# Optimization experiments

Hardware: AMD Instinct MI355X
Metric: run time of the kernel (lower is better)

## Reference

```python
import jax, jax.numpy as jnp
from jax import lax
import numpy as np

D_MODEL = 1024
BATCH = 8
SEQ = 8192
DEPTH = 1

GRID_W = 64
CTX_LEN = 256

NA_HEADS = 8
NA_HEAD_DIM = 64
NA_WIN_ROWS = 8
NA_WIN_COLS = 16
NA_WIDTH = NA_HEADS * NA_HEAD_DIM

GLA_HEADS = 4
GLA_KEY_DIM = 64
GLA_VAL_DIM = 128
GLA_QK_WIDTH = GLA_HEADS * GLA_KEY_DIM
GLA_V_WIDTH = GLA_HEADS * GLA_VAL_DIM
GLA_GATE_RANK = 16
GLA_GATE_TAU = 16.0
GLA_CHUNK = 64

MIX_WIDTH = NA_WIDTH + GLA_V_WIDTH
IN_SPLITS = (NA_WIDTH, NA_WIDTH, NA_WIDTH, GLA_QK_WIDTH, GLA_QK_WIDTH,
             GLA_V_WIDTH, GLA_V_WIDTH, GLA_GATE_RANK, GLA_GATE_RANK)
IN_WIDTH = 3 * NA_WIDTH + 2 * GLA_QK_WIDTH + 2 * GLA_V_WIDTH + 2 * GLA_GATE_RANK

FFN_HIDDEN = ((8 * D_MODEL + 3 * 256 - 1) // (3 * 256)) * 256
ROPE_BASE = 10000.0
NORM_EPS = 1e-6


def rmsnorm(x, g):
    xf = x.astype(jnp.float32)
    y = xf * lax.rsqrt(jnp.mean(xf * xf, axis=-1, keepdims=True) + NORM_EPS)
    return (y * g.astype(jnp.float32)).astype(x.dtype)


def modulate(x, shift, scale):
    return x * (1 + scale) + shift


def ada_mod(cond, w_mod, b_mod):
    return jnp.split(jax.nn.silu(cond) @ w_mod + b_mod, 6, axis=-1)


def split_proj(p):
    offs = [int(o) for o in np.cumsum(IN_SPLITS)[:-1]]
    return jnp.split(p, offs, axis=-1)


def to_heads(t, n_heads):
    b, l, _ = t.shape
    return t.reshape(b, l, n_heads, -1).transpose(0, 2, 1, 3)


def from_heads(t):
    b, h, l, d = t.shape
    return t.transpose(0, 2, 1, 3).reshape(b, l, h * d)


def rope_1d(x, pos):
    half = x.shape[-1] // 2
    inv = ROPE_BASE ** (-jnp.arange(half, dtype=jnp.float32) / half)
    ang = pos.astype(jnp.float32)[:, None] * inv[None, :]
    cos, sin = jnp.cos(ang).astype(x.dtype), jnp.sin(ang).astype(x.dtype)
    x1, x2 = x[..., :half], x[..., half:]
    return jnp.concatenate([x1 * cos - x2 * sin, x1 * sin + x2 * cos], axis=-1)


def axial_rope(x):
    l = x.shape[2]
    t = jnp.arange(l)
    half = x.shape[-1] // 2
    return jnp.concatenate([rope_1d(x[..., :half], t // GRID_W),
                            rope_1d(x[..., half:], t % GRID_W)], axis=-1)


def neighbourhood_attention(q, k, v, k_ctx, v_ctx, rpb):
    b, h, l, dh = q.shape
    rows = l // GRID_W
    kr = min(NA_WIN_ROWS, rows)
    kw = NA_WIN_COLS
    grid = lambda t: t.reshape(b, h, rows, GRID_W, dh)
    qg, kg, vg = grid(q * dh ** -0.5), grid(k), grid(v)
    cols = np.arange(GRID_W)
    col_start = np.clip(cols - kw // 2, 0, GRID_W - kw)
    col_idx = col_start[:, None] + np.arange(kw)[None, :]
    col_off = col_idx - cols[:, None] + (kw - 1)
    rpb_cols = rpb[:, :, col_off]

    def one_row(r):
        rs = jnp.clip(r - kr // 2, 0, rows - kr)
        q_r = lax.dynamic_index_in_dim(qg, r, axis=2, keepdims=False)
        k_band = lax.dynamic_slice_in_dim(kg, rs, kr, axis=2)
        v_band = lax.dynamic_slice_in_dim(vg, rs, kr, axis=2)
        k_win = k_band[:, :, :, col_idx]
        v_win = v_band[:, :, :, col_idx]
        row_off = rs + jnp.arange(kr) - r + (NA_WIN_ROWS - 1)
        bias = jnp.take(rpb_cols, row_off, axis=1).transpose(0, 2, 1, 3)
        s_loc = (jnp.einsum('bhcd,bhrcwd->bhcrw', q_r, k_win).astype(jnp.float32)
                 + bias[None].astype(jnp.float32))
        s_ctx = jnp.einsum('bhcd,bhnd->bhcn', q_r, k_ctx).astype(jnp.float32)
        s = jnp.concatenate([s_loc.reshape(b, h, GRID_W, kr * kw), s_ctx], axis=-1)
        p = jax.nn.softmax(s, axis=-1).astype(v.dtype)
        p_loc = p[..., :kr * kw].reshape(b, h, GRID_W, kr, kw)
        p_ctx = p[..., kr * kw:]
        return (jnp.einsum('bhcrw,bhrcwd->bhcd', p_loc, v_win)
                + jnp.einsum('bhcn,bhnd->bhcd', p_ctx, v_ctx))

    out = lax.map(one_row, jnp.arange(rows))
    return out.transpose(1, 2, 0, 3, 4).reshape(b, h, l, dh)


def ctx_self_attention(q, k, v):
    s = jnp.einsum('bhqd,bhkd->bhqk', q * q.shape[-1] ** -0.5, k).astype(jnp.float32)
    return jnp.einsum('bhqk,bhkd->bhqd', jax.nn.softmax(s, axis=-1).astype(v.dtype), v)


def gla_chunked(q, k, v, logg, s0):
    b_, h, l, _ = q.shape
    dv = v.shape[-1]
    n = l // GLA_CHUNK
    ch = lambda t: t.astype(jnp.float32).reshape(b_, h, n, GLA_CHUNK, t.shape[-1])
    q, k, v, logg = ch(q), ch(k), ch(v), ch(logg)
    bcum = jnp.cumsum(logg, axis=3)
    b_end = bcum[:, :, :, -1:, :]
    q_dec = q * jnp.exp(bcum)
    k_inv = k * jnp.exp(-bcum)
    k_end = k * jnp.exp(b_end - bcum)
    lower = jnp.tril(jnp.ones((GLA_CHUNK, GLA_CHUNK), dtype=bool))
    attn = jnp.where(lower, jnp.einsum('bhncd,bhnsd->bhncs', q_dec, k_inv), 0.0)
    o_intra = jnp.einsum('bhncs,bhnse->bhnce', attn, v)
    kv_chunk = jnp.einsum('bhncd,bhnce->bhnde', k_end, v)
    decay = jnp.exp(b_end[:, :, :, 0, :])

    def step(s, inp):
        d, kv = inp
        return d[..., None] * s + kv, s

    _, s_prev = lax.scan(step, s0.astype(jnp.float32),
                         (jnp.moveaxis(decay, 2, 0), jnp.moveaxis(kv_chunk, 2, 0)))
    s_prev = jnp.moveaxis(s_prev, 0, 2)
    o_inter = jnp.einsum('bhncd,bhnde->bhnce', q_dec, s_prev)
    return (o_intra + o_inter).reshape(b_, h, l, dv)


def gla_final_state(k, v, logg):
    k, v, logg = k.astype(jnp.float32), v.astype(jnp.float32), logg.astype(jnp.float32)
    bcum = jnp.cumsum(logg, axis=2)
    return jnp.einsum('bhtd,bhte->bhde', k * jnp.exp(bcum[:, :, -1:] - bcum), v)


def gla_output(o, r, gain):
    o = o * lax.rsqrt(jnp.mean(o * o, axis=-1, keepdims=True) + NORM_EPS)
    y = from_heads(o) * gain.astype(jnp.float32) * jax.nn.silu(r.astype(jnp.float32))
    return y.astype(r.dtype)


def project(h, w_in, wa2_f, ba_f, wa2_b, ba_b):
    na_q, na_k, na_v, gq, gk, gv, gr, af, ab = split_proj(h @ w_in)
    logf = jax.nn.log_sigmoid((af @ wa2_f + ba_f).astype(jnp.float32)) / GLA_GATE_TAU
    logb = jax.nn.log_sigmoid((ab @ wa2_b + ba_b).astype(jnp.float32)) / GLA_GATE_TAU
    return (to_heads(na_q, NA_HEADS), to_heads(na_k, NA_HEADS), to_heads(na_v, NA_HEADS),
            to_heads(gq, GLA_HEADS), to_heads(gk, GLA_HEADS), to_heads(gv, GLA_HEADS), gr,
            to_heads(logf, GLA_HEADS), to_heads(logb, GLA_HEADS))


def mixer(h, hc, w_in, na_rpb, wa2_f, ba_f, wa2_b, ba_b, gla_norm, w_out, with_ctx_out):
    nq, nk, nv, gq, gk, gv, gr, lf, lb = project(h, w_in, wa2_f, ba_f, wa2_b, ba_b)
    cnq, cnk, cnv, cgq, cgk, cgv, cgr, clf, clb = project(hc, w_in, wa2_f, ba_f, wa2_b, ba_b)
    flip = lambda t: jnp.flip(t, axis=2)
    na_out = from_heads(neighbourhood_attention(nq, nk, nv, cnk, cnv, na_rpb))
    gq = axial_rope(gq) * GLA_KEY_DIM ** -0.5
    gk = axial_rope(gk)
    s_f = gla_final_state(cgk, cgv, clf)
    s_b = gla_final_state(flip(cgk), flip(cgv), flip(clb))
    o = (gla_chunked(gq, gk, gv, lf, s_f)
         + flip(gla_chunked(flip(gq), flip(gk), flip(gv), flip(lb), s_b)))
    gla_out = gla_output(o, gr, gla_norm)
    y = jnp.concatenate([na_out, gla_out.astype(na_out.dtype)], axis=-1) @ w_out
    if not with_ctx_out:
        return y, None
    cgq = cgq * GLA_KEY_DIM ** -0.5
    zero = jnp.zeros_like(s_f)
    co = (gla_chunked(cgq, cgk, cgv, clf, zero)
          + flip(gla_chunked(flip(cgq), flip(cgk), flip(cgv), flip(clb), zero)))
    na_c = from_heads(ctx_self_attention(cnq, cnk, cnv))
    yc = jnp.concatenate([na_c, gla_output(co, cgr, gla_norm).astype(na_c.dtype)], axis=-1) @ w_out
    return y, yc


def swiglu(h, w_gate_up, w_down):
    g, u = jnp.split(h @ w_gate_up, 2, axis=-1)
    return (jax.nn.silu(g) * u) @ w_down


def setup_inputs(seed: int = 0) -> dict:
    key = jax.random.key(seed)
    ks = jax.random.split(key, 20)
    nrm = lambda k, shape, scale: jax.random.normal(k, shape, jnp.float32) * scale
    gain = lambda k, width: 1.0 + nrm(k, (DEPTH, width), 0.05)
    return {
        "x": nrm(ks[0], (BATCH, SEQ, D_MODEL), 1.0),
        "c": nrm(ks[1], (BATCH, D_MODEL), 1.0),
        "ctx": nrm(ks[2], (BATCH, CTX_LEN, D_MODEL), 1.0),
        "c_ctx": nrm(ks[3], (D_MODEL,), 1.0),
        "w_mod": nrm(ks[4], (DEPTH, D_MODEL, 6 * D_MODEL), 0.5 * D_MODEL ** -0.5),
        "b_mod": nrm(ks[5], (DEPTH, 6 * D_MODEL), 0.02),
        "norm_pre_mix": gain(ks[6], D_MODEL),
        "norm_post_mix": gain(ks[7], D_MODEL),
        "norm_pre_ffn": gain(ks[8], D_MODEL),
        "norm_post_ffn": gain(ks[9], D_MODEL),
        "w_in": nrm(ks[10], (DEPTH, D_MODEL, IN_WIDTH), D_MODEL ** -0.5),
        "na_rpb": nrm(ks[11], (DEPTH, NA_HEADS, 2 * NA_WIN_ROWS - 1, 2 * NA_WIN_COLS - 1), 0.1),
        "gla_wa2_f": nrm(ks[12], (DEPTH, GLA_GATE_RANK, GLA_QK_WIDTH), GLA_GATE_RANK ** -0.5),
        "gla_ba_f": nrm(ks[13], (DEPTH, GLA_QK_WIDTH), 0.1),
        "gla_wa2_b": nrm(ks[14], (DEPTH, GLA_GATE_RANK, GLA_QK_WIDTH), GLA_GATE_RANK ** -0.5),
        "gla_ba_b": nrm(ks[15], (DEPTH, GLA_QK_WIDTH), 0.1),
        "gla_norm": gain(ks[16], GLA_V_WIDTH),
        "w_out": nrm(ks[17], (DEPTH, MIX_WIDTH, D_MODEL), MIX_WIDTH ** -0.5),
        "w_gate_up": nrm(ks[18], (DEPTH, D_MODEL, 2 * FFN_HIDDEN), D_MODEL ** -0.5),
        "w_down": nrm(ks[19], (DEPTH, FFN_HIDDEN, D_MODEL), FFN_HIDDEN ** -0.5),
    }


def reference(x, c, ctx, c_ctx, w_mod, b_mod, norm_pre_mix, norm_post_mix, norm_pre_ffn,
              norm_post_ffn, w_in, na_rpb, gla_wa2_f, gla_ba_f, gla_wa2_b, gla_ba_b,
              gla_norm, w_out, w_gate_up, w_down):
    for i in range(DEPTH):
        last = i == DEPTH - 1
        sh1, sc1, gt1, sh2, sc2, gt2 = [m[:, None, :] for m in ada_mod(c, w_mod[i], b_mod[i])]
        csh1, csc1, cgt1, csh2, csc2, cgt2 = ada_mod(c_ctx, w_mod[i], b_mod[i])
        h = modulate(rmsnorm(x, norm_pre_mix[i]), sh1, sc1)
        hc = modulate(rmsnorm(ctx, norm_pre_mix[i]), csh1, csc1)
        y, yc = mixer(h, hc, w_in[i], na_rpb[i], gla_wa2_f[i], gla_ba_f[i], gla_wa2_b[i],
                      gla_ba_b[i], gla_norm[i], w_out[i], not last)
        x = x + gt1 * rmsnorm(y, norm_post_mix[i])
        h = modulate(rmsnorm(x, norm_pre_ffn[i]), sh2, sc2)
        x = x + gt2 * rmsnorm(swiglu(h, w_gate_up[i], w_down[i]), norm_post_ffn[i])
        if not last:
            ctx = ctx + cgt1 * rmsnorm(yc, norm_post_mix[i])
            hc = modulate(rmsnorm(ctx, norm_pre_ffn[i]), csh2, csc2)
            ctx = ctx + cgt2 * rmsnorm(swiglu(hc, w_gate_up[i], w_down[i]), norm_post_ffn[i])
    return x
```

## Files before the change

### kernel.hip

```cpp
#include <hip/hip_runtime.h>
#include <hip/hip_cooperative_groups.h>
#include <cstdio>
#include <cstdint>
namespace cg = cooperative_groups;

#ifndef MK_PER_PHASE
#define MK_PER_PHASE 0
#endif
#ifndef MK_REP_PHASE
#define MK_REP_PHASE -1
#endif
#ifndef MK_CG_SEAMS
#define MK_CG_SEAMS 0
#endif

namespace pg8 {
#define PG8_LAS __attribute__((address_space(3)))
typedef unsigned short bf16_t;
typedef short bf16x8 __attribute__((ext_vector_type(8)));
typedef float f32x4 __attribute__((ext_vector_type(4)));
typedef unsigned u32x4 __attribute__((ext_vector_type(4)));
constexpr int BM = 256, BK = 64, HALF = 128, HTB = HALF * BK * 2, STAGE_BYTES = 8 * HTB, NXCD = 8, WGM = 8;

__host__ __device__ __forceinline__ int lds_byte(int r, int c) { const int st = (r >> 4) * 2 + (c >> 5), rr = r & 15, cc = c & 31, ob = rr * 64 + cc * 2; return st * 1024 + (ob ^ (((ob >> 9) & 1) << 5)); }
// ... 391 lines not shown
    int curb = -1; f32x4 cA[4], cB[4];
#pragma unroll
    for (int j = 0; j < 4; ++j) { cA[j] = (f32x4){0.f, 0.f, 0.f, 0.f}; cB[j] = cA[j]; }
    for (int row0 = gw; row0 < MTOT; row0 += 2 * NGW) {
        const int nr = (row0 + NGW < MTOT) ? 2 : 1;
        f32x4 v[2][4];
#pragma unroll
        for (int q = 0; q < 2; ++q) { const int row = (q < nr) ? row0 + q * NGW : row0; const float* src = row < MLAT ? F.x + (size_t)row * DM : F.ctx + (size_t)(row - MLAT) * DM;
#pragma unroll
            for (int j = 0; j < 4; ++j) v[q][j] = __builtin_nontemporal_load((const f32x4*)src + F.lane + 64 * j); }
#pragma unroll
        for (int q = 0; q < 2; ++q) { if (q < nr) { const int row = row0 + q * NGW; const int b = row < MLAT ? (row >> 13) : 8; float ss = 0.f;
#pragma unroll
            for (int j = 0; j < 4; ++j) ss += (v[q][j][0] * v[q][j][0] + v[q][j][1] * v[q][j][1]) + (v[q][j][2] * v[q][j][2] + v[q][j][3] * v[q][j][3]);
            if (b != curb) { curb = b;
#pragma unroll
                for (int j = 0; j < 4; ++j) { const int col = 4 * (F.lane + 64 * j); const f32x4 g = *(const f32x4*)(F.g_pre_mix + col), sh = *(const f32x4*)(F.MOD + b * NMOD + col), sc = *(const f32x4*)(F.MOD + b * NMOD + DM + col);
                    cA[j] = g * (sc + 1.0f); cB[j] = sh; } }
            const float rstd = 1.0f / sqrtf(wave_sum(ss) * (1.0f / DM) + EPS);
#pragma unroll
            for (int j = 0; j < 4; ++j) { const f32x4 o = v[q][j] * rstd * cA[j] + cB[j]; u32x2 w; w.x = pk2(o[0], o[1]); w.y = pk2(o[2], o[3]); *(u32x2*)(F.H + (size_t)row * DM + 4 * (F.lane + 64 * j)) = w; } } }
    }
    float* scr = (float*)(F.lds + F.wave * 16384);
    constexpr int I_MAIN = 16 * 65, I_V = 16 * 32, I_OUT = 16 * 32, I_GU = 16 * 176, I_DOWN = 44 * 32, NITEMS = I_MAIN + I_V + I_OUT + I_GU + I_DOWN;
    for (int it = gw; it < NITEMS; it += NGW) {
        int r = it;
        if (r < I_MAIN) { const int kb = r / 65, nb = r % 65, dr = nb * 32; const int sc = dr < 1024 ? dr : (dr < 1536 ? dr + 512 : dr + 1024); transpose_item(F.w_in, 3104, kb * 64, sc, F.WMAIN, DM, dr, scr, F.lane); continue; } r -= I_MAIN;
        if (r < I_V) { const int kb = r / 32, nb = r % 32, dr = nb * 32; const int sc = dr < 512 ? dr + 1024 : dr + 1536; transpose_item(F.w_in, 3104, kb * 64, sc, F.WV, DM, dr, scr, F.lane); continue; } r -= I_V;
        if (r < I_OUT) { const int kb = r / 32, nb = r % 32; transpose_item(F.w_out, DM, kb * 64, nb * 32, F.WOUT, DM, nb * 32, scr, F.lane); continue; } r -= I_OUT;
        if (r < I_GU) { const int kb = r / 176, nb = r % 176, dr = nb * 32, pn = dr >> 8, jj = dr & 255; const int sc = jj < 128 ? 128 * pn + jj : FFN + 128 * pn + (jj - 128); transpose_item(F.w_gu, 2 * FFN, kb * 64, sc, F.WGU, DM, dr, scr, F.lane); continue; } r -= I_GU;
        { const int kb = r / 32, nb = r % 32; transpose_item(F.w_down, DM, kb * 64, nb * 32, F.WDOWN, FFN, nb * 32, scr, F.lane); }
    }
    for (int i = blockIdx.x * NTHREADS + F.tid; i < 224 * 1024 / 8; i += F.G * NTHREADS) *((u32x4*)(F.WMAIN + (size_t)2080 * DM) + i) = (u32x4){0u, 0u, 0u, 0u};
}

struct RopeCS { f32x4 c0, c1, s0, s1; };
__device__ __forceinline__ void rope_cs_issue(const float* rope, int dc, int posr, int posc, RopeCS& R) {
    const int pos = (dc >> 2) ? posc : posr, i0 = 8 * (dc & 1);
    R.c0 = *(const f32x4*)(rope + pos * 16 + i0); R.c1 = *(const f32x4*)(rope + pos * 16 + i0 + 4); R.s0 = *(const f32x4*)(rope + 2048 + pos * 16 + i0); R.s1 = *(const f32x4*)(rope + 2048 + pos * 16 + i0 + 4);
}
__device__ __forceinline__ int rope_partner(int dc) { return ((dc & 3) < 2) ? dc + 2 : dc - 2; }
__device__ __forceinline__ void rope_apply(const u32x4 mine, const u32x4 part, const RopeCS& R, int dc, bool do_rope, float (&o)[8]) {
    float a[8]; unpack8(mine, a);
    if (!do_rope) {
#pragma unroll
        for (int j = 0; j < 8; ++j) o[j] = a[j];
        return; }
    float p[8]; unpack8(part, p);
    const bool first = (dc & 3) < 2;
    const float cs[8] = {R.c0[0], R.c0[1], R.c0[2], R.c0[3], R.c1[0], R.c1[1], R.c1[2], R.c1[3]}, sn[8] = {R.s0[0], R.s0[1], R.s0[2], R.s0[3], R.s1[0], R.s1[1], R.s1[2], R.s1[3]};
#pragma unroll
    for (int j = 0; j < 8; ++j) o[j] = first ? (a[j] * cs[j] - p[j] * sn[j]) : (p[j] * sn[j] + a[j] * cs[j]);
}
constexpr int AS16 = 40;
__device__ __forceinline__ void gate_mfma(const bf16* as16, int half, int dirofs, const bf16x8 wb, float ba, int lane, float (&lg)[8]) {
    const int i = lane & 15, fq = lane >> 4, kap = 8 * (i >> 2) + (i & 3);
    const bf16x8 zero = (bf16x8){0, 0, 0, 0, 0, 0, 0, 0};
    bf16x8 a0 = *(const bf16x8*)(as16 + (32 * half + kap) * AS16 + dirofs + 8 * (fq & 1));
    bf16x8 a1 = *(const bf16x8*)(as16 + (32 * half + kap + 4) * AS16 + dirofs + 8 * (fq & 1));
    if (fq >= 2) { a0 = zero; a1 = zero; }
    const f32x4 z0 = __builtin_amdgcn_mfma_f32_16x16x32_bf16(a0, wb, (f32x4){0.f, 0.f, 0.f, 0.f}, 0, 0, 0), z1 = __builtin_amdgcn_mfma_f32_16x16x32_bf16(a1, wb, (f32x4){0.f, 0.f, 0.f, 0.f}, 0, 0, 0);
#pragma unroll
    for (int r = 0; r < 4; ++r) { lg[r] = logsig16(z0[r] + ba); lg[4 + r] = logsig16(z1[r] + ba); }
}
__device__ __forceinline__ void stage_gate_weights(const Frame& F, u32x4* WB, float* BAS) {
    for (int e = F.tid; e < 2048; e += NTHREADS) { const int ln = e & 63, dt = (e >> 6) & 3, dirh = e >> 8, fq = ln >> 4, dd = ln & 15; const float* wa = (dirh >> 2) ? F.wa2_b : F.wa2_f; const int hh = dirh & 3;
        u32x4 v = (u32x4){0u, 0u, 0u, 0u};
        if (fq < 2) { float t[8];
#pragma unroll
            for (int jj = 0; jj < 8; ++jj) t[jj] = wa[(8 * fq + jj) * 256 + hh * 64 + 16 * dt + dd];
            v.x = pk2(t[0], t[1]); v.y = pk2(t[2], t[3]); v.z = pk2(t[4], t[5]); v.w = pk2(t[6], t[7]); }
        WB[e] = v; }
    { const int dh = F.tid >> 6, dd = F.tid & 63; BAS[F.tid] = ((dh >> 2) ? F.ba_b : F.ba_f)[(dh & 3) * 64 + dd]; }
}

__device__ __forceinline__ void ph3_gla_kv(const Frame& F) {
    float* KF = (float*)F.lds;
    bf16* ASb = (bf16*)(KF + 64 * 68);
    float* STF = (float*)(ASb + 64 * AS16);
    float* STB = STF + 512;
    bf16* KETF = (bf16*)(STB + 512);
    bf16* KETB = KETF + 64 * 72;
    u32x4* WB = (u32x4*)(KETB + 64 * 72);
    float* BAS = (float*)(WB + 2048);
    const int tid = F.tid, lane = F.lane, w = F.wave;
    stage_gate_weights(F, WB, BAS);
    __syncthreads();
    const int c = tid >> 3, dc = tid & 7, pdc = rope_partner(dc), fr = lane & 15, fq = lane >> 4;
    auto geom = [&](int it, int& h, int& ch, int& tok0, bool& isctx, size_t& itf, size_t& itb) {
        const int n = it % NCH, bh = it / NCH; h = bh & 3; const int b = bh >> 2;
        isctx = n < 4; ch = isctx ? n : n - 4;
        tok0 = isctx ? MLAT + b * CTXL + 64 * ch : b * SEQ + 64 * ch;
        const int nb = isctx ? 3 - n : 4 + (127 - ch);
        itf = (size_t)(bh * 2) * NCH + n; itb = (size_t)(bh * 2 + 1) * NCH + nb;
    };
    u32x4 pkm, pkp, paw; RopeCS pcs; bf16x8 pbv[2];
    auto issue_a = [&](int it) { int h, ch, tok0; bool isctx; size_t itf, itb; geom(it, h, ch, tok0, isctx, itf, itb);
        pkm = *(const u32x4*)(F.P1 + p1_off(tok0 + c, CGK + h * 64 + 8 * dc)); pkp = *(const u32x4*)(F.P1 + p1_off(tok0 + c, CGK + h * 64 + 8 * pdc)); paw = *(const u32x4*)(F.P1 + p1_off(tok0 + c, CAF + 8 * (dc & 3)));
        rope_cs_issue(F.ROPE, dc, ch, c, pcs); };
    auto issue_c = [&](int it) { int h, ch, tok0; bool isctx; size_t itf, itb; geom(it, h, ch, tok0, isctx, itf, itb);
        pbv[0] = *(const bf16x8*)(F.VT + vt_off(512 + h * 128 + 16 * w + fr, tok0 + 8 * fq)); pbv[1] = *(const bf16x8*)(F.VT + vt_off(512 + h * 128 + 16 * w + fr, tok0 + 32 + 8 * fq)); };
    const int NIT = 32 * NCH;
    if ((int)blockIdx.x < NIT) { issue_a(blockIdx.x); issue_c(blockIdx.x); }
    for (int it = blockIdx.x; it < NIT; it += F.G) {
        int h, ch, tok0; bool isctx; size_t itf, itb; geom(it, h, ch, tok0, isctx, itf, itb);
        const int itn = (it + F.G < NIT) ? it + F.G : it;
        {
            float k8[8];
            rope_apply(pkm, pkp, pcs, dc, !isctx, k8);
            *(f32x4*)(KF + c * 68 + 8 * dc) = (f32x4){k8[0], k8[1], k8[2], k8[3]}; *(f32x4*)(KF + c * 68 + 8 * dc + 4) = (f32x4){k8[4], k8[5], k8[6], k8[7]};
            if (dc < 4) *(u32x4*)(ASb + c * AS16 + 8 * dc) = paw;
            issue_a(itn);
        }
        const int gdt = w & 3, ghalf = w >> 2, d = 16 * gdt + fr, seg = 4 * ghalf + fq;
        const bf16x8 wbf = __builtin_bit_cast(bf16x8, WB[(h * 4 + gdt) * 64 + lane]), wbb = __builtin_bit_cast(bf16x8, WB[((4 + h) * 4 + gdt) * 64 + lane]);
        const float baf = BAS[h * 64 + d], bab = BAS[(4 + h) * 64 + d];
        __syncthreads();
        {
            float rf[8], rb[8];
            gate_mfma(ASb, ghalf, 0, wbf, baf, lane, rf);
            gate_mfma(ASb, ghalf, 16, wbb, bab, lane, rb);
#pragma unroll
            for (int i = 1; i < 8; ++i) rf[i] += rf[i - 1];
#pragma unroll
            for (int i = 6; i >= 0; --i) rb[i] += rb[i + 1];
            STF[seg * 64 + d] = rf[7]; STB[seg * 64 + d] = rb[0];
            __syncthreads();
            float offf = 0.f, offb = 0.f, bendf = 0.f, bendb = 0.f;
#pragma unroll
            for (int s2 = 0; s2 < 8; ++s2) { const float tf = STF[s2 * 64 + d], tb = STB[s2 * 64 + d]; bendf += tf; bendb += tb; if (s2 < seg) offf += tf; if (s2 > seg) offb += tb; }
            float kef[8], keb[8];
#pragma unroll
            for (int i = 0; i < 8; ++i) { const float kk = KF[(8 * seg + i) * 68 + d]; kef[i] = kk * __expf(bendf - (offf + rf[i])); keb[i] = kk * __expf(bendb - (offb + rb[i])); }
            u32x4 o; o.x = pk2(kef[0], kef[1]); o.y = pk2(kef[2], kef[3]); o.z = pk2(kef[4], kef[5]); o.w = pk2(kef[6], kef[7]);
            *(u32x4*)(KETF + d * 72 + 8 * seg) = o;
            o.x = pk2(keb[0], keb[1]); o.y = pk2(keb[2], keb[3]); o.z = pk2(keb[4], keb[5]); o.w = pk2(keb[6], keb[7]);
            *(u32x4*)(KETB + d * 72 + 8 * seg) = o;
            if (seg == 0) F.DEC[itf * 64 + d] = __expf(bendf);
            if (seg == 1) F.DEC[itb * 64 + d] = __expf(bendb);
        }
        __syncthreads();
        {
            const bf16x8 bv0 = pbv[0], bv1 = pbv[1];
            bf16* dstf = F.KV + (itf * 128 + 16 * w + fr) * 64 + 8 * fq; bf16* dstb = F.KV + (itb * 128 + 16 * w + fr) * 64 + 8 * fq;
            const int kapr = 8 * (fr >> 2) + (fr & 3);
#pragma unroll
            for (int p = 0; p < 2; ++p) { f32x4 af_[2], ab_[2];
#pragma unroll
                for (int t = 0; t < 2; ++t) { const int row = 32 * p + kapr + 4 * t; f32x4 accf = (f32x4){0.f, 0.f, 0.f, 0.f}, accb = accf;
                    const bf16x8 af0 = *(const bf16x8*)(KETF + row * 72 + 8 * fq), af1 = *(const bf16x8*)(KETF + row * 72 + 32 + 8 * fq);
                    const bf16x8 ab0 = *(const bf16x8*)(KETB + row * 72 + 8 * fq), ab1 = *(const bf16x8*)(KETB + row * 72 + 32 + 8 * fq);
                    accf = __builtin_amdgcn_mfma_f32_16x16x32_bf16(af0, bv0, accf, 0, 0, 0); accb = __builtin_amdgcn_mfma_f32_16x16x32_bf16(ab0, bv0, accb, 0, 0, 0);
                    accf = __builtin_amdgcn_mfma_f32_16x16x32_bf16(af1, bv1, accf, 0, 0, 0); accb = __builtin_amdgcn_mfma_f32_16x16x32_bf16(ab1, bv1, accb, 0, 0, 0);
                    af_[t] = accf; ab_[t] = accb; }
                u32x4 o; o.x = pk2(af_[0][0], af_[0][1]); o.y = pk2(af_[0][2], af_[0][3]); o.z = pk2(af_[1][0], af_[1][1]); o.w = pk2(af_[1][2], af_[1][3]); *(u32x4*)(dstf + 32 * p) = o;
                o.x = pk2(ab_[0][0], ab_[0][1]); o.y = pk2(ab_[0][2], ab_[0][3]); o.z = pk2(ab_[1][0], ab_[1][1]); o.w = pk2(ab_[1][2], ab_[1][3]); *(u32x4*)(dstb + 32 * p) = o; }
            issue_c(itn);
        }
    }
    __syncthreads();
}

__device__ __forceinline__ void ph4_gla_scan(const Frame& F) {
    constexpr int UB = 12;
    for (int idx = blockIdx.x * NTHREADS + F.tid; idx < 64 * 2048; idx += F.G * NTHREADS) {
        const int seq = idx >> 11, within = idx & 2047, e = within >> 4, d = 4 * (within & 15);
        bf16* p = F.KV + ((size_t)seq * NCH * 128 + e) * 64 + d; const float* dp = F.DEC + (size_t)seq * NCH * 64 + d;
        float s0 = 0.f, s1 = 0.f, s2 = 0.f, s3 = 0.f;
        for (int n0 = 0; n0 < NCH; n0 += UB) {
            u32x2 kv[UB]; f32x4 dc[UB];
#pragma unroll
            for (int u = 0; u < UB; ++u) { kv[u] = *(const u32x2*)(p + (size_t)(n0 + u) * 128 * 64); dc[u] = *(const f32x4*)(dp + (n0 + u) * 64); }
#pragma unroll
            for (int u = 0; u < UB; ++u) {
                u32x2 o; o.x = pk2(s0, s1); o.y = pk2(s2, s3); *(u32x2*)(p + (size_t)(n0 + u) * 128 * 64) = o;
                s0 = dc[u][0] * s0 + bflo(kv[u].x); s1 = dc[u][1] * s1 + bfhi(kv[u].x); s2 = dc[u][2] * s2 + bflo(kv[u].y); s3 = dc[u][3] * s3 + bfhi(kv[u].y); }
        }
    }
}

__device__ __forceinline__ void ph5_gla_out(const Frame& F) {
    float* BCF = (float*)F.lds;
    float* BCB = BCF + 64 * 68;
    float* STF = BCB + 64 * 68;
    float* STB = STF + 512;
    bf16* ASb = (bf16*)(STB + 512);
    float* SS = (float*)(ASb + 64 * AS16);
    bf16* QDF = (bf16*)(SS + 512);
    bf16* KIF = QDF + 64 * 72;
    bf16* QDB = KIF + 64 * 72;
    bf16* KIB = QDB + 64 * 72;
    bf16* AT = KIB + 64 * 72;
    u32x4* WB = (u32x4*)(AT + 64 * 72);
    float* BAS = (float*)(WB + 2048);
    const int tid = F.tid, lane = F.lane, w = F.wave, fr = lane & 15, fq = lane >> 4;
    stage_gate_weights(F, WB, BAS);
    __syncthreads();
    const int c = tid >> 3, dc = tid & 7, pdc = rope_partner(dc);
    u32x4 pqm, pqp, pkm, pkp, paw; RopeCS pcs; u32x2 pgr[4]; bf16x8 pav[2], pasf[2], pasb[2];
    auto issue_a = [&](int it) { const int j = it & 127, h = (it >> 7) & 3, b = it >> 9; const int tok0 = b * SEQ + 64 * j;
        pqm = *(const u32x4*)(F.P1 + p1_off(tok0 + c, CGQ + h * 64 + 8 * dc)); pqp = *(const u32x4*)(F.P1 + p1_off(tok0 + c, CGQ + h * 64 + 8 * pdc));
        pkm = *(const u32x4*)(F.P1 + p1_off(tok0 + c, CGK + h * 64 + 8 * dc)); pkp = *(const u32x4*)(F.P1 + p1_off(tok0 + c, CGK + h * 64 + 8 * pdc));
        paw = *(const u32x4*)(F.P1 + p1_off(tok0 + c, CAF + 8 * (dc & 3)));
        rope_cs_issue(F.ROPE, dc, j, c, pcs);
#pragma unroll
        for (int ct = 0; ct < 4; ++ct) pgr[ct] = *(const u32x2*)(F.P1 + p1_off(tok0 + 16 * ct + fr, CGR + h * 128 + 16 * w + 4 * fq)); };
    auto issue_e = [&](int it) { const int j = it & 127, h = (it >> 7) & 3, b = it >> 9; const int tok0 = b * SEQ + 64 * j;
        const int seqf = (b * 4 + h) * 2, seqb = seqf + 1;
        const bf16* vrow = F.VT + vt_off(512 + h * 128 + 16 * w + fr, tok0 + 8 * fq); const bf16* vrow1 = F.VT + vt_off(512 + h * 128 + 16 * w + fr, tok0 + 32 + 8 * fq);
        const bf16* sfp = F.KV + (((size_t)seqf * NCH + 4 + j) * 128 + 16 * w + fr) * 64 + 8 * fq;
        const bf16* sbp = F.KV + (((size_t)seqb * NCH + 4 + (127 - j)) * 128 + 16 * w + fr) * 64 + 8 * fq;
        pav[0] = *(const bf16x8*)vrow; pav[1] = *(const bf16x8*)vrow1; pasf[0] = *(const bf16x8*)sfp; pasf[1] = *(const bf16x8*)(sfp + 32); pasb[0] = *(const bf16x8*)sbp; pasb[1] = *(const bf16x8*)(sbp + 32); };
    const int NIT = NB * 4 * 128;
    if ((int)blockIdx.x < NIT) { issue_a(blockIdx.x); issue_e(blockIdx.x); }
    for (int it = blockIdx.x; it < NIT; it += F.G) {
        const int j = it & 127, h = (it >> 7) & 3, b = it >> 9;
        const int tok0 = b * SEQ + 64 * j;
        const int itn = (it + F.G < NIT) ? it + F.G : it;
        float q8[8], k8[8]; u32x2 gr[4];
        {
            rope_apply(pqm, pqp, pcs, dc, true, q8);
            rope_apply(pkm, pkp, pcs, dc, true, k8);
            if (dc < 4) *(u32x4*)(ASb + c * AS16 + 8 * dc) = paw;
#pragma unroll
            for (int ct = 0; ct < 4; ++ct) gr[ct] = pgr[ct];
            issue_a(itn);
        }
        {
            const int gdt = w & 3, ghalf = w >> 2, d = 16 * gdt + fr, seg = 4 * ghalf + fq;
            const bf16x8 wbf = __builtin_bit_cast(bf16x8, WB[(h * 4 + gdt) * 64 + lane]), wbb = __builtin_bit_cast(bf16x8, WB[((4 + h) * 4 + gdt) * 64 + lane]);
            const float baf = BAS[h * 64 + d], bab = BAS[(4 + h) * 64 + d];
            __syncthreads();
            float rf[8], rb[8];
            gate_mfma(ASb, ghalf, 0, wbf, baf, lane, rf);
            gate_mfma(ASb, ghalf, 16, wbb, bab, lane, rb);
#pragma unroll
            for (int i = 1; i < 8; ++i) rf[i] += rf[i - 1];
#pragma unroll
            for (int i = 6; i >= 0; --i) rb[i] += rb[i + 1];
            STF[seg * 64 + d] = rf[7]; STB[seg * 64 + d] = rb[0];
            __syncthreads();
            float offf = 0.f, offb = 0.f;
#pragma unroll
            for (int s2 = 0; s2 < 8; ++s2) { if (s2 < seg) offf += STF[s2 * 64 + d]; if (s2 > seg) offb += STB[s2 * 64 + d]; }
#pragma unroll
            for (int i = 0; i < 8; ++i) { BCF[(8 * seg + i) * 68 + d] = offf + rf[i]; BCB[(8 * seg + i) * 68 + d] = offb + rb[i]; }
        }
        __syncthreads();
        {
            const f32x4 f0 = *(const f32x4*)(BCF + c * 68 + 8 * dc), f1 = *(const f32x4*)(BCF + c * 68 + 8 * dc + 4), b0 = *(const f32x4*)(BCB + c * 68 + 8 * dc), b1 = *(const f32x4*)(BCB + c * 68 + 8 * dc + 4);
            const float bf[8] = {f0[0], f0[1], f0[2], f0[3], f1[0], f1[1], f1[2], f1[3]}, bb[8] = {b0[0], b0[1], b0[2], b0[3], b1[0], b1[1], b1[2], b1[3]};
            float qf[8], kf[8], qb[8], kb[8];
#pragma unroll
            for (int i = 0; i < 8; ++i) { qf[i] = q8[i] * __expf(bf[i]) * 0.125f; kf[i] = k8[i] * __expf(-bf[i]); qb[i] = q8[i] * __expf(bb[i]) * 0.125f; kb[i] = k8[i] * __expf(-bb[i]); }
            u32x4 o;
            o.x = pk2(qf[0], qf[1]); o.y = pk2(qf[2], qf[3]); o.z = pk2(qf[4], qf[5]); o.w = pk2(qf[6], qf[7]); *(u32x4*)(QDF + c * 72 + 8 * dc) = o;
            o.x = pk2(kf[0], kf[1]); o.y = pk2(kf[2], kf[3]); o.z = pk2(kf[4], kf[5]); o.w = pk2(kf[6], kf[7]); *(u32x4*)(KIF + c * 72 + 8 * dc) = o;
            o.x = pk2(qb[0], qb[1]); o.y = pk2(qb[2], qb[3]); o.z = pk2(qb[4], qb[5]); o.w = pk2(qb[6], qb[7]); *(u32x4*)(QDB + c * 72 + 8 * dc) = o;
            o.x = pk2(kb[0], kb[1]); o.y = pk2(kb[2], kb[3]); o.z = pk2(kb[4], kb[5]); o.w = pk2(kb[6], kb[7]); *(u32x4*)(KIB + c * 72 + 8 * dc) = o;
        }
        __syncthreads();
        {
            const int ct = w & 3, sp = w >> 2;
            const bf16x8 bqf0 = *(const bf16x8*)(QDF + (16 * ct + fr) * 72 + 8 * fq), bqf1 = *(const bf16x8*)(QDF + (16 * ct + fr) * 72 + 32 + 8 * fq);
            const bf16x8 bqb0 = *(const bf16x8*)(QDB + (16 * ct + fr) * 72 + 8 * fq), bqb1 = *(const bf16x8*)(QDB + (16 * ct + fr) * 72 + 32 + 8 * fq);
#pragma unroll
            for (int t = 0; t < 2; ++t) { const int st = 2 * sp + t;
                f32x4 af = (f32x4){0.f, 0.f, 0.f, 0.f}, ab = af;
                af = __builtin_amdgcn_mfma_f32_16x16x32_bf16(*(const bf16x8*)(KIF + (16 * st + fr) * 72 + 8 * fq), bqf0, af, 0, 0, 0);
                af = __builtin_amdgcn_mfma_f32_16x16x32_bf16(*(const bf16x8*)(KIF + (16 * st + fr) * 72 + 32 + 8 * fq), bqf1, af, 0, 0, 0);
                ab = __builtin_amdgcn_mfma_f32_16x16x32_bf16(*(const bf16x8*)(KIB + (16 * st + fr) * 72 + 8 * fq), bqb0, ab, 0, 0, 0);
                ab = __builtin_amdgcn_mfma_f32_16x16x32_bf16(*(const bf16x8*)(KIB + (16 * st + fr) * 72 + 32 + 8 * fq), bqb1, ab, 0, 0, 0);
                const int cc = 16 * ct + fr, s0 = 16 * st + 4 * fq; float tt[4];
#pragma unroll
                for (int r = 0; r < 4; ++r) { const int s = s0 + r; tt[r] = (s <= cc ? af[r] : 0.f) + (s >= cc ? ab[r] : 0.f); }
                u32x2 o; o.x = pk2(tt[0], tt[1]); o.y = pk2(tt[2], tt[3]); *(u32x2*)(AT + cc * 72 + s0) = o; }
        }
        __syncthreads();
        f32x4 o4[4];
        {
#pragma unroll
            for (int ct = 0; ct < 4; ++ct) { f32x4 acc = (f32x4){0.f, 0.f, 0.f, 0.f};
#pragma unroll
                for (int ks = 0; ks < 2; ++ks) {
                    acc = __builtin_amdgcn_mfma_f32_16x16x32_bf16(pav[ks], *(const bf16x8*)(AT + (16 * ct + fr) * 72 + 32 * ks + 8 * fq), acc, 0, 0, 0);
                    acc = __builtin_amdgcn_mfma_f32_16x16x32_bf16(pasf[ks], *(const bf16x8*)(QDF + (16 * ct + fr) * 72 + 32 * ks + 8 * fq), acc, 0, 0, 0);
                    acc = __builtin_amdgcn_mfma_f32_16x16x32_bf16(pasb[ks], *(const bf16x8*)(QDB + (16 * ct + fr) * 72 + 32 * ks + 8 * fq), acc, 0, 0, 0); }
                o4[ct] = acc;
                float p = (acc[0] * acc[0] + acc[1] * acc[1]) + (acc[2] * acc[2] + acc[3] * acc[3]); p += __shfl_xor(p, 16); p += __shfl_xor(p, 32);
                if (fq == 0) SS[w * 64 + 16 * ct + fr] = p; }
            issue_e(itn);
        }
        __syncthreads();
        {
            const f32x4 gn = *(const f32x4*)(F.gla_norm + h * 128 + 16 * w + 4 * fq);
#pragma unroll
            for (int ct = 0; ct < 4; ++ct) { const int cc = 16 * ct + fr; float tot = 0.f;
#pragma unroll
                for (int w2 = 0; w2 < 8; ++w2) tot += SS[w2 * 64 + cc];
// ... 191 lines not shown
            if (b != curb) { curb = b;
#pragma unroll
                for (int j = 0; j < 4; ++j) { const int col = 4 * (F.lane + 64 * j); const float* mb = F.MOD + b * NMOD; c2[j] = *(const f32x4*)(mb + 5 * DM + col) * *(const f32x4*)(F.g_post_ffn + col); } }
            const float rstd2 = 1.0f / sqrtf(sq2 * (1.0f / DM) + EPS);
#pragma unroll
            for (int j = 0; j < 4; ++j) { const f32x4 x1 = (f32x4){bflo(xw[q][j].x), bfhi(xw[q][j].x), bflo(xw[q][j].y), bfhi(xw[q][j].y)}, d = (f32x4){bflo(dw[q][j].x), bfhi(dw[q][j].x), bflo(dw[q][j].y), bfhi(dw[q][j].y)};
                const f32x4 o = x1 + c2[j] * (d * rstd2); *((f32x4*)(F.out + (size_t)row * DM) + F.lane + 64 * j) = o; } } }
    }
}

struct Args { const float* in[20]; float* out; unsigned char* ws; int ph_lo, ph_hi; };
constexpr int NPHASES = 11;

__global__ void __launch_bounds__(NTHREADS, 2) mk_fwd(Args args) {
    extern __shared__ __attribute__((aligned(16))) unsigned char lds[];
    cg::grid_group grid = cg::this_grid();
    Frame F;
    F.lds = lds; F.tid = threadIdx.x; F.lane = F.tid & 63; F.wave = __builtin_amdgcn_readfirstlane(F.tid >> 6); F.G = gridDim.x;
    F.x = args.in[0]; F.c = args.in[1]; F.ctx = args.in[2]; F.c_ctx = args.in[3]; F.w_mod = args.in[4]; F.b_mod = args.in[5]; F.g_pre_mix = args.in[6]; F.g_post_mix = args.in[7];
    F.g_pre_ffn = args.in[8]; F.g_post_ffn = args.in[9]; F.w_in = args.in[10]; F.rpb = args.in[11]; F.wa2_f = args.in[12]; F.ba_f = args.in[13]; F.wa2_b = args.in[14]; F.ba_b = args.in[15];
    F.gla_norm = args.in[16]; F.w_out = args.in[17]; F.w_gu = args.in[18]; F.w_down = args.in[19]; F.out = args.out;
    unsigned char* ws = args.ws;
    F.MOD = (float*)(ws + WS_MOD); F.ROPE = (float*)(ws + WS_ROPE); F.DEC = (float*)(ws + WS_DEC); F.SSQ1 = (float*)(ws + WS_SSQ1); F.SSQ2 = (float*)(ws + WS_SSQ2);
    F.WMAIN = (bf16*)(ws + WS_WMAIN); F.WV = (bf16*)(ws + WS_WV); F.WOUT = (bf16*)(ws + WS_WOUT); F.WGU = (bf16*)(ws + WS_WGU); F.WDOWN = (bf16*)(ws + WS_WDOWN);
    F.H = (bf16*)(ws + WS_H); F.P1 = (bf16*)(ws + WS_P1); F.VT = (bf16*)(ws + WS_VT); F.KV = (bf16*)(ws + WS_KV); F.MIX = (bf16*)(ws + WS_MIX); F.Y = (bf16*)(ws + WS_Y); F.ACT = (bf16*)(ws + WS_ACT); F.DOWN = (bf16*)(ws + WS_DOWN); F.X1B = (bf16*)(ws + WS_X1B);
    PG8_LAS unsigned char* glds = (PG8_LAS unsigned char*)lds;
    const int lo = args.ph_lo, hi = args.ph_hi;
    volatile unsigned* MISC = (volatile unsigned*)(lds + LDS_BYTES - 128);
    if (F.tid < 32) MISC[F.tid] = 0u;
    __syncthreads();
    XcdBarrier xbar = xcd_barrier_post((unsigned*)(ws + WS_CTL) + 4096, MISC + 8);
#define IN(k) (lo <= (k) && (k) < hi)
#define REP(k) ((MK_REP_PHASE == (k)) ? 2 : 1)
#define SEAM(k) do { if (IN(k) && IN((k) + 1)) { if ((k) < MK_CG_SEAMS) grid.sync(); else xcd_barrier(xbar); } } while (0)

    if (IN(0)) for (int rep = 0; rep < REP(0); ++rep) ph0_mod(F);
    SEAM(0);
    if (IN(1)) for (int rep = 0; rep < REP(1); ++rep) ph1_rows(F);
    SEAM(1);
    if (IN(2)) for (int rep = 0; rep < REP(2); ++rep) {
        pg8::Gemm g1{F.H, F.WMAIN, MTOT, LDP, DM}, g2{F.WV, F.H, 1024, MTOT, DM};
        pg8::DualOrder S; S.o1.init(g1, F.G, (int)blockIdx.x); S.o2.init(g2, F.G, (int)blockIdx.x); S.G = F.G; S.c = (int)blockIdx.x;
        pg8::EpiDual E{pg8::EpiStore{F.P1, MTOT}, pg8::EpiStoreBlk{F.VT, 1024}};
        pg8::gemm_phase<pg8::EpiDual, pg8::DualOrder, true, true>(glds, g1, S, E);
    }
    SEAM(2);
    if (IN(3)) { for (int rep = 0; rep < REP(3); ++rep) ph3_gla_kv(F); for (int rep = 0; rep < REP(11); ++rep) ph5_na(F); }
    SEAM(3);
    if (IN(4)) ph4_gla_scan(F);
    if (MK_REP_PHASE == 4) { xcd_barrier(xbar); ph3_gla_kv(F); xcd_barrier(xbar); ph4_gla_scan(F); }
    SEAM(4);
    if (IN(5)) { for (int rep = 0; rep < REP(5); ++rep) ph5_gla_out(F); }
    SEAM(5);
    if (IN(6)) for (int rep = 0; rep < REP(6); ++rep) { pg8::Gemm g{F.MIX, F.WOUT, MLAT, DM, DM}; pg8::StaticOrder S; S.init(g, F.G, (int)blockIdx.x, 1); pg8::EpiStoreSsq E{F.Y, DM, F.SSQ1};
        pg8::gemm_phase<pg8::EpiStoreSsq, pg8::StaticOrder, true, true>(glds, g, S, E); }
    SEAM(6);
    if (IN(7)) for (int rep = 0; rep < REP(7); ++rep) ph7_mid(F);
    SEAM(7);
    if (IN(8)) for (int rep = 0; rep < REP(8); ++rep) { pg8::Gemm g{F.H, F.WGU, MLAT, 2 * FFN, DM}; pg8::StaticOrder S; S.init(g, F.G, (int)blockIdx.x); pg8::EpiSwiglu E{F.ACT, FFN};
        pg8::gemm_phase<pg8::EpiSwiglu, pg8::StaticOrder, true, true>(glds, g, S, E); }
    SEAM(8);
    if (IN(9)) for (int rep = 0; rep < REP(9); ++rep) { pg8::Gemm g{F.ACT, F.WDOWN, MLAT, DM, FFN}; pg8::StaticOrder S; S.init(g, F.G, (int)blockIdx.x, 1); pg8::EpiStoreSsq E{F.DOWN, DM, F.SSQ2};
        pg8::gemm_phase<pg8::EpiStoreSsq, pg8::StaticOrder, true, true>(glds, g, S, E); }
    SEAM(9);
    if (IN(10)) for (int rep = 0; rep < REP(10); ++rep) ph10_final(F);
#undef IN
#undef SEAM
#undef REP
}

extern "C" void kernel_launch(void* const* d_in, const int* in_sizes, int n_in, void* d_out, int out_size, void* d_ws, size_t ws_size, hipStream_t stream) {
    static int grid = 0;
    if (grid == 0) {
        if (n_in != 20 || in_sizes[0] != MLAT * DM || out_size != MLAT * DM || ws_size < WS_END) { fprintf(stderr, "kernel_launch: unexpected shapes (n_in %d, in0 %d, out %d, ws %zu)\n", n_in, n_in > 0 ? in_sizes[0] : -1, out_size, ws_size); grid = -1; return; }
        int dev = 0, cus = 0, per_cu = 0;
        if (hipGetDevice(&dev) != hipSuccess || hipDeviceGetAttribute(&cus, hipDeviceAttributeMultiprocessorCount, dev) != hipSuccess) { fprintf(stderr, "kernel_launch: device query failed\n"); grid = -1; return; }
        if (hipFuncSetAttribute((const void*)mk_fwd, hipFuncAttributeMaxDynamicSharedMemorySize, LDS_BYTES) != hipSuccess) { fprintf(stderr, "kernel_launch: hipFuncSetAttribute failed\n"); grid = -1; return; }
        if (hipOccupancyMaxActiveBlocksPerMultiprocessor(&per_cu, (const void*)mk_fwd, NTHREADS, LDS_BYTES) != hipSuccess || per_cu < 1) { fprintf(stderr, "kernel_launch: occupancy query says %d blocks per CU\n", per_cu); (void)hipGetLastError(); grid = -1; return; }
        grid = cus;
    }
    if (grid < 0) return;
    if (hipMemsetAsync((char*)d_ws + WS_CTL, 0, CTL_ZERO_BYTES, stream) != hipSuccess) { fprintf(stderr, "kernel_launch: hipMemsetAsync failed\n"); return; }
    Args a{};
    for (int i = 0; i < 20; ++i) a.in[i] = (const float*)d_in[i];
    a.out = (float*)d_out; a.ws = (unsigned char*)d_ws;
#if MK_PER_PHASE
    for (int p = 0; p < NPHASES; ++p) { a.ph_lo = p; a.ph_hi = p + 1; void* kargs[] = {&a};
        hipError_t e = hipLaunchCooperativeKernel((const void*)mk_fwd, dim3(grid), dim3(NTHREADS), kargs, LDS_BYTES, stream);
        if (e != hipSuccess) { fprintf(stderr, "kernel_launch: launch of phase %d failed: %s\n", p, hipGetErrorString(e)); break; } }
#else
    a.ph_lo = 0; a.ph_hi = NPHASES; void* kargs[] = {&a};
    hipError_t e = hipLaunchCooperativeKernel((const void*)mk_fwd, dim3(grid), dim3(NTHREADS), kargs, LDS_BYTES, stream);
    if (e != hipSuccess) fprintf(stderr, "kernel_launch: cooperative launch failed: %s (grid %d)\n", hipGetErrorString(e), grid);
#endif
}
```

Measured before the change: 2.084 ms.

## Compute GLA gate cumsums per direction in registers with shuffles instead of LDS

The low-rank forget-gate computation in the GLA kv and output phases is restructured. Each wave now handles one direction and loads its gate activations straight from global memory into MFMA operands. It combines per-segment cumulative sums with cross-lane shuffles, which removes the LDS staging buffers and one block barrier per iteration. The output-projection GEMM's static tile order also drops an extra init argument, which changes its scheduling. The risk is the extra global loads per wave and different numerical summation order.

```diff
diff --git a/kernel.hip b/kernel.hip
--- a/kernel.hip
+++ b/kernel.hip
@@ -467,17 +467,6 @@
 #pragma unroll
     for (int j = 0; j < 8; ++j) o[j] = first ? (a[j] * cs[j] - p[j] * sn[j]) : (p[j] * sn[j] + a[j] * cs[j]);
 }
-constexpr int AS16 = 40;
-__device__ __forceinline__ void gate_mfma(const bf16* as16, int half, int dirofs, const bf16x8 wb, float ba, int lane, float (&lg)[8]) {
-    const int i = lane & 15, fq = lane >> 4, kap = 8 * (i >> 2) + (i & 3);
-    const bf16x8 zero = (bf16x8){0, 0, 0, 0, 0, 0, 0, 0};
-    bf16x8 a0 = *(const bf16x8*)(as16 + (32 * half + kap) * AS16 + dirofs + 8 * (fq & 1));
-    bf16x8 a1 = *(const bf16x8*)(as16 + (32 * half + kap + 4) * AS16 + dirofs + 8 * (fq & 1));
-    if (fq >= 2) { a0 = zero; a1 = zero; }
-    const f32x4 z0 = __builtin_amdgcn_mfma_f32_16x16x32_bf16(a0, wb, (f32x4){0.f, 0.f, 0.f, 0.f}, 0, 0, 0), z1 = __builtin_amdgcn_mfma_f32_16x16x32_bf16(a1, wb, (f32x4){0.f, 0.f, 0.f, 0.f}, 0, 0, 0);
-#pragma unroll
-    for (int r = 0; r < 4; ++r) { lg[r] = logsig16(z0[r] + ba); lg[4 + r] = logsig16(z1[r] + ba); }
-}
 __device__ __forceinline__ void stage_gate_weights(const Frame& F, u32x4* WB, float* BAS) {
     for (int e = F.tid; e < 2048; e += NTHREADS) { const int ln = e & 63, dt = (e >> 6) & 3, dirh = e >> 8, fq = ln >> 4, dd = ln & 15; const float* wa = (dirh >> 2) ? F.wa2_b : F.wa2_f; const int hh = dirh & 3;
         u32x4 v = (u32x4){0u, 0u, 0u, 0u};
@@ -489,12 +478,42 @@
     { const int dh = F.tid >> 6, dd = F.tid & 63; BAS[F.tid] = ((dh >> 2) ? F.ba_b : F.ba_f)[(dh & 3) * 64 + dd]; }
 }
 
+__device__ __forceinline__ void gate_cum16(const bf16x8 (&a)[2][2], const bf16x8 wb, float ba, int dir, int lane, float (&r)[2][8], float& bend) {
+    const int fq = lane >> 4, dl = lane & 15;
+#pragma unroll
+    for (int h2 = 0; h2 < 2; ++h2)
+#pragma unroll
+        for (int t = 0; t < 2; ++t) { const f32x4 z = __builtin_amdgcn_mfma_f32_16x16x32_bf16(a[h2][t], wb, (f32x4){0.f, 0.f, 0.f, 0.f}, 0, 0, 0);
+#pragma unroll
+            for (int q = 0; q < 4; ++q) r[h2][4 * t + q] = logsig16(z[q] + ba); }
+    if (dir == 0) {
+#pragma unroll
+        for (int h2 = 0; h2 < 2; ++h2)
+#pragma unroll
+            for (int i = 1; i < 8; ++i) r[h2][i] += r[h2][i - 1];
+    } else {
+#pragma unroll
+        for (int h2 = 0; h2 < 2; ++h2)
+#pragma unroll
+            for (int i = 6; i >= 0; --i) r[h2][i] += r[h2][i + 1];
+    }
+    const float T0 = dir ? r[0][0] : r[0][7], T1 = dir ? r[1][0] : r[1][7];
+    float t0[4], t1[4];
+#pragma unroll
+    for (int k = 0; k < 4; ++k) { t0[k] = __shfl(T0, dl + 16 * k); t1[k] = __shfl(T1, dl + 16 * k); }
+    const float s0 = (t0[0] + t0[1]) + (t0[2] + t0[3]), s1 = (t1[0] + t1[1]) + (t1[2] + t1[3]);
+    float o0 = 0.f, o1 = 0.f;
+#pragma unroll
+    for (int k = 0; k < 4; ++k) { const bool in = dir ? (k > fq) : (k < fq); o0 += in ? t0[k] : 0.f; o1 += in ? t1[k] : 0.f; }
+    if (dir == 0) o1 += s0; else o0 += s1;
+    bend = s0 + s1;
+#pragma unroll
+    for (int i = 0; i < 8; ++i) { r[0][i] += o0; r[1][i] += o1; }
+}
+
 __device__ __forceinline__ void ph3_gla_kv(const Frame& F) {
     float* KF = (float*)F.lds;
-    bf16* ASb = (bf16*)(KF + 64 * 68);
-    float* STF = (float*)(ASb + 64 * AS16);
-    float* STB = STF + 512;
-    bf16* KETF = (bf16*)(STB + 512);
+    bf16* KETF = (bf16*)(KF + 64 * 68);
     bf16* KETB = KETF + 64 * 72;
     u32x4* WB = (u32x4*)(KETB + 64 * 72);
     float* BAS = (float*)(WB + 2048);
@@ -509,9 +528,14 @@
         const int nb = isctx ? 3 - n : 4 + (127 - ch);
         itf = (size_t)(bh * 2) * NCH + n; itb = (size_t)(bh * 2 + 1) * NCH + nb;
     };
-    u32x4 pkm, pkp, paw; RopeCS pcs; bf16x8 pbv[2];
+    const int gdir = w >> 2, gdt = w & 3, gd = 16 * gdt + fr, gkap = 8 * (fr >> 2) + (fr & 3);
+    u32x4 pkm, pkp; RopeCS pcs; bf16x8 pbv[2], pga[2][2];
     auto issue_a = [&](int it) { int h, ch, tok0; bool isctx; size_t itf, itb; geom(it, h, ch, tok0, isctx, itf, itb);
-        pkm = *(const u32x4*)(F.P1 + p1_off(tok0 + c, CGK + h * 64 + 8 * dc)); pkp = *(const u32x4*)(F.P1 + p1_off(tok0 + c, CGK + h * 64 + 8 * pdc)); paw = *(const u32x4*)(F.P1 + p1_off(tok0 + c, CAF + 8 * (dc & 3)));
+        pkm = *(const u32x4*)(F.P1 + p1_off(tok0 + c, CGK + h * 64 + 8 * dc)); pkp = *(const u32x4*)(F.P1 + p1_off(tok0 + c, CGK + h * 64 + 8 * pdc));
+#pragma unroll
+        for (int h2 = 0; h2 < 2; ++h2)
+#pragma unroll
+            for (int t = 0; t < 2; ++t) pga[h2][t] = *(const bf16x8*)(F.P1 + p1_off(tok0 + 32 * h2 + gkap + 4 * t, CAF + 16 * gdir + 8 * (fq & 1)));
         rope_cs_issue(F.ROPE, dc, ch, c, pcs); };
     auto issue_c = [&](int it) { int h, ch, tok0; bool isctx; size_t itf, itb; geom(it, h, ch, tok0, isctx, itf, itb);
         pbv[0] = *(const bf16x8*)(F.VT + vt_off(512 + h * 128 + 16 * w + fr, tok0 + 8 * fq)); pbv[1] = *(const bf16x8*)(F.VT + vt_off(512 + h * 128 + 16 * w + fr, tok0 + 32 + 8 * fq)); };
@@ -520,39 +544,31 @@
     for (int it = blockIdx.x; it < NIT; it += F.G) {
         int h, ch, tok0; bool isctx; size_t itf, itb; geom(it, h, ch, tok0, isctx, itf, itb);
         const int itn = (it + F.G < NIT) ? it + F.G : it;
+        float gr_[2][8], bend;
         {
             float k8[8];
             rope_apply(pkm, pkp, pcs, dc, !isctx, k8);
             *(f32x4*)(KF + c * 68 + 8 * dc) = (f32x4){k8[0], k8[1], k8[2], k8[3]}; *(f32x4*)(KF + c * 68 + 8 * dc + 4) = (f32x4){k8[4], k8[5], k8[6], k8[7]};
-            if (dc < 4) *(u32x4*)(ASb + c * AS16 + 8 * dc) = paw;
+            const bf16x8 zero = (bf16x8){0, 0, 0, 0, 0, 0, 0, 0};
+            bf16x8 ga[2][2];
+#pragma unroll
+            for (int h2 = 0; h2 < 2; ++h2)
+#pragma unroll
+                for (int t = 0; t < 2; ++t) ga[h2][t] = (fq < 2) ? pga[h2][t] : zero;
             issue_a(itn);
-        }
-        const int gdt = w & 3, ghalf = w >> 2, d = 16 * gdt + fr, seg = 4 * ghalf + fq;
-        const bf16x8 wbf = __builtin_bit_cast(bf16x8, WB[(h * 4 + gdt) * 64 + lane]), wbb = __builtin_bit_cast(bf16x8, WB[((4 + h) * 4 + gdt) * 64 + lane]);
-        const float baf = BAS[h * 64 + d], bab = BAS[(4 + h) * 64 + d];
+            const bf16x8 wb = __builtin_bit_cast(bf16x8, WB[((gdir * 4 + h) * 4 + gdt) * 64 + lane]); const float ba = BAS[(gdir * 4 + h) * 64 + gd];
+            gate_cum16(ga, wb, ba, gdir, lane, gr_, bend);
+        }
         __syncthreads();
         {
-            float rf[8], rb[8];
-            gate_mfma(ASb, ghalf, 0, wbf, baf, lane, rf);
-            gate_mfma(ASb, ghalf, 16, wbb, bab, lane, rb);
-#pragma unroll
-            for (int i = 1; i < 8; ++i) rf[i] += rf[i - 1];
-#pragma unroll
-            for (int i = 6; i >= 0; --i) rb[i] += rb[i + 1];
-            STF[seg * 64 + d] = rf[7]; STB[seg * 64 + d] = rb[0];
-            __syncthreads();
-            float offf = 0.f, offb = 0.f, bendf = 0.f, bendb = 0.f;
-#pragma unroll
-            for (int s2 = 0; s2 < 8; ++s2) { const float tf = STF[s2 * 64 + d], tb = STB[s2 * 64 + d]; bendf += tf; bendb += tb; if (s2 < seg) offf += tf; if (s2 > seg) offb += tb; }
-            float kef[8], keb[8];
-#pragma unroll
-            for (int i = 0; i < 8; ++i) { const float kk = KF[(8 * seg + i) * 68 + d]; kef[i] = kk * __expf(bendf - (offf + rf[i])); keb[i] = kk * __expf(bendb - (offb + rb[i])); }
-            u32x4 o; o.x = pk2(kef[0], kef[1]); o.y = pk2(kef[2], kef[3]); o.z = pk2(kef[4], kef[5]); o.w = pk2(kef[6], kef[7]);
-            *(u32x4*)(KETF + d * 72 + 8 * seg) = o;
-            o.x = pk2(keb[0], keb[1]); o.y = pk2(keb[2], keb[3]); o.z = pk2(keb[4], keb[5]); o.w = pk2(keb[6], keb[7]);
-            *(u32x4*)(KETB + d * 72 + 8 * seg) = o;
-            if (seg == 0) F.DEC[itf * 64 + d] = __expf(bendf);
-            if (seg == 1) F.DEC[itb * 64 + d] = __expf(bendb);
+            bf16* KET = gdir ? KETB : KETF;
+#pragma unroll
+            for (int h2 = 0; h2 < 2; ++h2) { float ke[8];
+#pragma unroll
+                for (int i = 0; i < 8; ++i) ke[i] = KF[(32 * h2 + 8 * fq + i) * 68 + gd] * __expf(bend - gr_[h2][i]);
+                u32x4 o; o.x = pk2(ke[0], ke[1]); o.y = pk2(ke[2], ke[3]); o.z = pk2(ke[4], ke[5]); o.w = pk2(ke[6], ke[7]);
+                *(u32x4*)(KET + gd * 72 + 32 * h2 + 8 * fq) = o; }
+            if (fq == 0) F.DEC[(gdir ? itb : itf) * 64 + gd] = __expf(bend);
         }
         __syncthreads();
         {
@@ -597,10 +613,7 @@
 __device__ __forceinline__ void ph5_gla_out(const Frame& F) {
     float* BCF = (float*)F.lds;
     float* BCB = BCF + 64 * 68;
-    float* STF = BCB + 64 * 68;
-    float* STB = STF + 512;
-    bf16* ASb = (bf16*)(STB + 512);
-    float* SS = (float*)(ASb + 64 * AS16);
+    float* SS = BCB + 64 * 68;
     bf16* QDF = (bf16*)(SS + 512);
     bf16* KIF = QDF + 64 * 72;
     bf16* QDB = KIF + 64 * 72;
@@ -612,11 +625,15 @@
     stage_gate_weights(F, WB, BAS);
     __syncthreads();
     const int c = tid >> 3, dc = tid & 7, pdc = rope_partner(dc);
-    u32x4 pqm, pqp, pkm, pkp, paw; RopeCS pcs; u32x2 pgr[4]; bf16x8 pav[2], pasf[2], pasb[2];
+    const int gdir = w >> 2, gdt = w & 3, gd = 16 * gdt + fr, gkap = 8 * (fr >> 2) + (fr & 3);
+    u32x4 pqm, pqp, pkm, pkp; RopeCS pcs; u32x2 pgr[4]; bf16x8 pav[2], pasf[2], pasb[2], pga[2][2];
     auto issue_a = [&](int it) { const int j = it & 127, h = (it >> 7) & 3, b = it >> 9; const int tok0 = b * SEQ + 64 * j;
         pqm = *(const u32x4*)(F.P1 + p1_off(tok0 + c, CGQ + h * 64 + 8 * dc)); pqp = *(const u32x4*)(F.P1 + p1_off(tok0 + c, CGQ + h * 64 + 8 * pdc));
         pkm = *(const u32x4*)(F.P1 + p1_off(tok0 + c, CGK + h * 64 + 8 * dc)); pkp = *(const u32x4*)(F.P1 + p1_off(tok0 + c, CGK + h * 64 + 8 * pdc));
-        paw = *(const u32x4*)(F.P1 + p1_off(tok0 + c, CAF + 8 * (dc & 3)));
+#pragma unroll
+        for (int h2 = 0; h2 < 2; ++h2)
+#pragma unroll
+            for (int t = 0; t < 2; ++t) pga[h2][t] = *(const bf16x8*)(F.P1 + p1_off(tok0 + 32 * h2 + gkap + 4 * t, CAF + 16 * gdir + 8 * (fq & 1)));
         rope_cs_issue(F.ROPE, dc, j, c, pcs);
 #pragma unroll
         for (int ct = 0; ct < 4; ++ct) pgr[ct] = *(const u32x2*)(F.P1 + p1_off(tok0 + 16 * ct + fr, CGR + h * 128 + 16 * w + 4 * fq)); };
@@ -636,30 +653,22 @@
         {
             rope_apply(pqm, pqp, pcs, dc, true, q8);
             rope_apply(pkm, pkp, pcs, dc, true, k8);
-            if (dc < 4) *(u32x4*)(ASb + c * AS16 + 8 * dc) = paw;
 #pragma unroll
             for (int ct = 0; ct < 4; ++ct) gr[ct] = pgr[ct];
+            const bf16x8 zero = (bf16x8){0, 0, 0, 0, 0, 0, 0, 0};
+            bf16x8 ga[2][2];
+#pragma unroll
+            for (int h2 = 0; h2 < 2; ++h2)
+#pragma unroll
+                for (int t = 0; t < 2; ++t) ga[h2][t] = (fq < 2) ? pga[h2][t] : zero;
             issue_a(itn);
-        }
-        {
-            const int gdt = w & 3, ghalf = w >> 2, d = 16 * gdt + fr, seg = 4 * ghalf + fq;
-            const bf16x8 wbf = __builtin_bit_cast(bf16x8, WB[(h * 4 + gdt) * 64 + lane]), wbb = __builtin_bit_cast(bf16x8, WB[((4 + h) * 4 + gdt) * 64 + lane]);
-            const float baf = BAS[h * 64 + d], bab = BAS[(4 + h) * 64 + d];
-            __syncthreads();
-            float rf[8], rb[8];
-            gate_mfma(ASb, ghalf, 0, wbf, baf, lane, rf);
-            gate_mfma(ASb, ghalf, 16, wbb, bab, lane, rb);
-#pragma unroll
-            for (int i = 1; i < 8; ++i) rf[i] += rf[i - 1];
-#pragma unroll
-            for (int i = 6; i >= 0; --i) rb[i] += rb[i + 1];
-            STF[seg * 64 + d] = rf[7]; STB[seg * 64 + d] = rb[0];
-            __syncthreads();
-            float offf = 0.f, offb = 0.f;
-#pragma unroll
-            for (int s2 = 0; s2 < 8; ++s2) { if (s2 < seg) offf += STF[s2 * 64 + d]; if (s2 > seg) offb += STB[s2 * 64 + d]; }
-#pragma unroll
-            for (int i = 0; i < 8; ++i) { BCF[(8 * seg + i) * 68 + d] = offf + rf[i]; BCB[(8 * seg + i) * 68 + d] = offb + rb[i]; }
+            const bf16x8 wb = __builtin_bit_cast(bf16x8, WB[((gdir * 4 + h) * 4 + gdt) * 64 + lane]); const float ba = BAS[(gdir * 4 + h) * 64 + gd];
+            float r[2][8], bend; gate_cum16(ga, wb, ba, gdir, lane, r, bend);
+            float* BC = gdir ? BCB : BCF;
+#pragma unroll
+            for (int h2 = 0; h2 < 2; ++h2)
+#pragma unroll
+                for (int i = 0; i < 8; ++i) BC[(32 * h2 + 8 * fq + i) * 68 + gd] = r[h2][i];
         }
         __syncthreads();
         {
@@ -957,7 +966,7 @@
     SEAM(4);
     if (IN(5)) { for (int rep = 0; rep < REP(5); ++rep) ph5_gla_out(F); }
     SEAM(5);
-    if (IN(6)) for (int rep = 0; rep < REP(6); ++rep) { pg8::Gemm g{F.MIX, F.WOUT, MLAT, DM, DM}; pg8::StaticOrder S; S.init(g, F.G, (int)blockIdx.x, 1); pg8::EpiStoreSsq E{F.Y, DM, F.SSQ1};
+    if (IN(6)) for (int rep = 0; rep < REP(6); ++rep) { pg8::Gemm g{F.MIX, F.WOUT, MLAT, DM, DM}; pg8::StaticOrder S; S.init(g, F.G, (int)blockIdx.x); pg8::EpiStoreSsq E{F.Y, DM, F.SSQ1};
         pg8::gemm_phase<pg8::EpiStoreSsq, pg8::StaticOrder, true, true>(glds, g, S, E); }
     SEAM(6);
     if (IN(7)) for (int rep = 0; rep < REP(7); ++rep) ph7_mid(F);
```

Result: no change. 2.073 ms (-0.5%).
